# Optimization experiments

Hardware: AMD Instinct MI355X
Metric: run time of the kernel (lower is better)

Reference implementation:

```python
"""One hybrid decoder layer with parallel head groups (Hymba-style), plus a final RMSNorm.

Inputs:
  x (BATCH, SEQ, D_MODEL) residual stream, c (BATCH, D_MODEL) per-sequence conditioning vector,
  plus stacked per-layer weights with a leading DEPTH axis.
Output: (BATCH, SEQ, D_MODEL).

The mixer sub-layer has one combined input projection whose columns are split between
  group A: multi-head latent attention (low-rank q / kv, decoupled rotary key), dense causal,
           swept in 128-query blocks;
  group B: sliding-window (128) grouped-query attention with ALiBi and per-head sinks,
           computed on banded 128-blocks (own block + previous block).
Group outputs are concatenated and mixed by one output projection. The channel mixer is a
squared-ReLU MLP. Both sub-layers are pre-RMSNorm + adaLN shift/scale/gate from c.
"""
import jax, jax.numpy as jnp
from jax import lax

D_MODEL = 1024
BATCH = 8
SEQ = 2048
DEPTH = 1

MLA_HEADS = 8
MLA_NOPE = 64
MLA_ROPE = 32
MLA_V = 64
Q_LORA = 384
KV_LORA = 256
ROPE_THETA = 10000.0
SWA_HEADS = 8
SWA_KV_HEADS = 2
SWA_HEAD_DIM = 64
WINDOW = 128
Q_BLOCK = 128
D_FF = 4 * D_MODEL
EPS = 1e-6
MIX_WIDTH = MLA_HEADS * MLA_V + SWA_HEADS * SWA_HEAD_DIM
SWA_Q_COLS = SWA_HEADS * SWA_HEAD_DIM
SWA_KV_COLS = SWA_KV_HEADS * SWA_HEAD_DIM
IN_COLS = Q_LORA + KV_LORA + MLA_ROPE + SWA_Q_COLS + 2 * SWA_KV_COLS
N_MOD = 6


def rmsnorm(x, g):
    xf = x.astype(jnp.float32)
    y = xf * lax.rsqrt(jnp.mean(xf * xf, axis=-1, keepdims=True) + EPS)
    return (y * g.astype(jnp.float32)).astype(x.dtype)


def rope(x, pos):
    r = x.shape[-1]
    freqs = ROPE_THETA ** (-jnp.arange(0, r, 2, dtype=jnp.float32) / r)
    ang = pos[:, None] * freqs[None, :]
    cos = jnp.cos(ang)[None, :, None, :]
    sin = jnp.sin(ang)[None, :, None, :]
    xf = x.astype(jnp.float32)
    x1, x2 = xf[..., : r // 2], xf[..., r // 2:]
    out = jnp.concatenate([x1 * cos - x2 * sin, x1 * sin + x2 * cos], axis=-1)
    return out.astype(x.dtype)


def alibi_slopes(n):
    return jnp.asarray([2.0 ** (-8.0 * (h + 1) / n) for h in range(n)], dtype=jnp.float32)


def mla_group(q_lat, kv_lat, k_rope, g_qa, w_qb, g_kva, w_kvb):
    b, s, _ = q_lat.shape
    q = jnp.einsum('bsr,rhd->bshd', rmsnorm(q_lat, g_qa), w_qb)
    kv = jnp.einsum('bsr,rhd->bshd', rmsnorm(kv_lat, g_kva), w_kvb)
    pos = jnp.arange(s, dtype=jnp.float32)
    q_nope = q[..., :MLA_NOPE]
    q_pe = rope(q[..., MLA_NOPE:], pos)
    k_nope = kv[..., :MLA_NOPE]
    v = kv[..., MLA_NOPE:]
    k_pe = rope(k_rope[:, :, None, :], pos)[:, :, 0, :]
    scale = (MLA_NOPE + MLA_ROPE) ** -0.5
    nb = s // Q_BLOCK
    qn_b = q_nope.reshape(b, nb, Q_BLOCK, MLA_HEADS, MLA_NOPE).transpose(1, 0, 2, 3, 4)
    qp_b = q_pe.reshape(b, nb, Q_BLOCK, MLA_HEADS, MLA_ROPE).transpose(1, 0, 2, 3, 4)
    kpos = jnp.arange(s)

    def block(args):
        i, qn, qp = args
        sc = (jnp.einsum('bqhd,bkhd->bhqk', qn, k_nope).astype(jnp.float32)
              + jnp.einsum('bqhd,bkd->bhqk', qp, k_pe).astype(jnp.float32)) * scale
        qpos = i * Q_BLOCK + jnp.arange(Q_BLOCK)
        causal = kpos[None, :] <= qpos[:, None]
        sc = jnp.where(causal[None, None], sc, -jnp.inf)
        p = jax.nn.softmax(sc, axis=-1).astype(v.dtype)
        return jnp.einsum('bhqk,bkhd->bqhd', p, v)

    out = lax.map(block, (jnp.arange(nb), qn_b, qp_b))
    return out.transpose(1, 0, 2, 3, 4).reshape(b, s, MLA_HEADS * MLA_V)


def swa_group(q, k, v, sinks):
    b, s, _ = q.shape
    nb = s // Q_BLOCK
    grp = SWA_HEADS // SWA_KV_HEADS
    qb = q.reshape(b, nb, Q_BLOCK, SWA_KV_HEADS, grp, SWA_HEAD_DIM)
    kb = k.reshape(b, nb, Q_BLOCK, SWA_KV_HEADS, SWA_HEAD_DIM)
    vb = v.reshape(b, nb, Q_BLOCK, SWA_KV_HEADS, SWA_HEAD_DIM)
    zpad = jnp.zeros_like(kb[:, :1])
    kw = jnp.concatenate([jnp.concatenate([zpad, kb[:, :-1]], axis=1), kb], axis=2)
    vw = jnp.concatenate([jnp.concatenate([zpad, vb[:, :-1]], axis=1), vb], axis=2)
    sc = jnp.einsum('bnqkgd,bnjkd->bnkgqj', qb, kw).astype(jnp.float32) * (SWA_HEAD_DIM ** -0.5)
    qi = jnp.arange(Q_BLOCK)[:, None] + Q_BLOCK
    kj = jnp.arange(2 * Q_BLOCK)[None, :]
    dist = qi - kj
    blk = jnp.arange(nb)
    valid = ((dist >= 0) & (dist < WINDOW))[None] & ((blk[:, None, None] > 0) | (kj[None] >= Q_BLOCK))
    slopes = alibi_slopes(SWA_HEADS).reshape(SWA_KV_HEADS, grp)
    sc = sc - slopes[:, :, None, None] * dist.astype(jnp.float32)[None, None]
    sc = jnp.where(valid[None, :, None, None], sc, -jnp.inf)
    sink = jnp.broadcast_to(sinks.astype(jnp.float32).reshape(1, 1, SWA_KV_HEADS, grp, 1, 1),
                            sc.shape[:-1] + (1,))
    p = jax.nn.softmax(jnp.concatenate([sc, sink], axis=-1), axis=-1)[..., :-1]
    out = jnp.einsum('bnkgqj,bnjkd->bnqkgd', p.astype(v.dtype), vw)
    return out.reshape(b, s, SWA_Q_COLS)


def setup_inputs(seed: int = 0) -> dict:
    key = jax.random.key(seed)
    ks = jax.random.split(key, 20)
    n = jax.random.normal
    f32 = jnp.float32
    return {
        "x": n(ks[0], (BATCH, SEQ, D_MODEL), f32),
        "c": n(ks[1], (BATCH, D_MODEL), f32),
        "w_ada": n(ks[2], (DEPTH, D_MODEL, N_MOD * D_MODEL), f32) * D_MODEL ** -0.5,
        "b_ada": n(ks[3], (DEPTH, N_MOD * D_MODEL), f32) * 0.02,
        "norm_mix_g": 1.0 + 0.05 * n(ks[4], (DEPTH, D_MODEL), f32),
        "w_in": n(ks[5], (DEPTH, D_MODEL, IN_COLS), f32) * D_MODEL ** -0.5,
        "g_qa": 1.0 + 0.05 * n(ks[6], (DEPTH, Q_LORA), f32),
        "w_qb": n(ks[7], (DEPTH, Q_LORA, MLA_HEADS, MLA_NOPE + MLA_ROPE), f32) * Q_LORA ** -0.5,
        "g_kva": 1.0 + 0.05 * n(ks[8], (DEPTH, KV_LORA), f32),
        "w_kvb": n(ks[9], (DEPTH, KV_LORA, MLA_HEADS, MLA_NOPE + MLA_V), f32) * KV_LORA ** -0.5,
        "sinks": 0.5 * n(ks[10], (DEPTH, SWA_HEADS), f32),
        "w_o": n(ks[11], (DEPTH, MIX_WIDTH, D_MODEL), f32) * MIX_WIDTH ** -0.5,
        "norm_mlp_g": 1.0 + 0.05 * n(ks[12], (DEPTH, D_MODEL), f32),
        "w_up": n(ks[13], (DEPTH, D_MODEL, D_FF), f32) * D_MODEL ** -0.5,
        "w_down": n(ks[14], (DEPTH, D_FF, D_MODEL), f32) * D_FF ** -0.5,
        "final_g": 1.0 + 0.05 * n(ks[15], (D_MODEL,), f32),
    }


def reference(x, c, w_ada, b_ada, norm_mix_g, w_in, g_qa, w_qb, g_kva, w_kvb, sinks,
              w_o, norm_mlp_g, w_up, w_down, final_g):
    o1 = Q_LORA
    o2 = o1 + KV_LORA
    o3 = o2 + MLA_ROPE
    o4 = o3 + SWA_Q_COLS
    o5 = o4 + SWA_KV_COLS
    silu_c = jax.nn.silu(c)
    for l in range(DEPTH):
        mod = jnp.einsum('bd,de->be', silu_c, w_ada[l]) + b_ada[l]
        sh1, sc1, g1, sh2, sc2, g2 = jnp.split(mod[:, None, :], N_MOD, axis=-1)
        h = rmsnorm(x, norm_mix_g[l]) * (1.0 + sc1) + sh1
        proj = jnp.einsum('bsd,de->bse', h, w_in[l])
        y_mla = mla_group(proj[..., :o1], proj[..., o1:o2], proj[..., o2:o3],
                          g_qa[l], w_qb[l], g_kva[l], w_kvb[l])
        y_swa = swa_group(proj[..., o3:o4], proj[..., o4:o5], proj[..., o5:], sinks[l])
        mix = jnp.concatenate([y_mla, y_swa], axis=-1)
        x = x + g1 * jnp.einsum('bse,ed->bsd', mix, w_o[l])
        h = rmsnorm(x, norm_mlp_g[l]) * (1.0 + sc2) + sh2
        u = jnp.square(jax.nn.relu(jnp.einsum('bsd,df->bsf', h, w_up[l])))
        x = x + g2 * jnp.einsum('bsf,fd->bsd', u, w_down[l])
    return rmsnorm(x, final_g)
```

## Files before the change

kernel.hip:

```cpp
#include <hip/hip_runtime.h>
#include <hip/hip_cooperative_groups.h>
#include <cstdio>
#include <cstdint>
namespace cg = cooperative_groups;

#define LAS __attribute__((address_space(3)))
typedef unsigned short bf16_t;
typedef short bf16x8 __attribute__((ext_vector_type(8)));
typedef short s16x4 __attribute__((ext_vector_type(4)));
typedef float f32x4 __attribute__((ext_vector_type(4)));
typedef float f32x2 __attribute__((ext_vector_type(2)));
typedef float f32x16 __attribute__((ext_vector_type(16)));
typedef unsigned u32x4 __attribute__((ext_vector_type(4)));
typedef unsigned u32x2 __attribute__((ext_vector_type(2)));
typedef __bf16 bf2_t __attribute__((ext_vector_type(2)));

#ifndef MK_PER_PHASE
#define MK_PER_PHASE 0
#endif

constexpr int NB = 8, SEQ = 2048, DM = 1024, MT = NB * SEQ, FF = 4096;
constexpr int NPROJ = 1536, IN_COLS = 1440;
constexpr int QL = 384, KVL = 256;
constexpr int QW = 768, KVW = 1024;
constexpr float EPS = 1e-6f;
constexpr float LOG2E = 1.4426950408889634f;
constexpr float QSC_MLA = 0.10206207261596575f * LOG2E;
constexpr float QSC_SWA = 0.125f * LOG2E;

constexpr size_t MiB = 1u << 20;
constexpr size_t WS_MOD = 0, WS_SSQQ = 256 * 1024, WS_SSQKV = 320 * 1024, WS_BAR = 384 * 1024, WS_ZERO_BYTES = 400 * 1024;
constexpr size_t WS_ROPE = 1 * MiB;
constexpr size_t WS_WIN = 2 * MiB, WS_WQB = 5 * MiB, WS_WKVB = 6 * MiB, WS_WO = 7 * MiB, WS_WUP = 9 * MiB, WS_WDN = 17 * MiB;
constexpr size_t WS_H = 25 * MiB, WS_PROJ = 57 * MiB, WS_Q = 105 * MiB, WS_KN = 129 * MiB, WS_VTM = 145 * MiB, WS_VTS = 161 * MiB, WS_MIX = 165 * MiB;
constexpr size_t WS_U = 57 * MiB;
constexpr size_t WS_END = 197 * MiB;
constexpr int LDS_BYTES = 131072 + 256;

__device__ __forceinline__ unsigned pk2(float lo, float hi) { f32x2 v = {lo, hi}; bf2_t r = __builtin_convertvector(v, bf2_t); return __builtin_bit_cast(unsigned, r); }
__device__ __forceinline__ bf16_t f2bf(float f) { return (bf16_t)(pk2(f, 0.f) & 0xffffu); }
__device__ __forceinline__ float wave_sum(float v) {
#pragma unroll
    for (int o = 1; o < 64; o <<= 1) v += __shfl_xor(v, o);
    return v;
}

namespace pg8 {
constexpr int BM = 256, BK = 64, HALF = 128, HTB = HALF * BK * 2, STAGE_BYTES = 8 * HTB, NXCD = 8, WGM = 8;
__host__ __device__ __forceinline__ int lds_byte(int r, int c) { const int st = (r >> 4) * 2 + (c >> 5), rr = r & 15, cc = c & 31, ob = rr * 64 + cc * 2; return st * 1024 + (ob ^ (((ob >> 9) & 1) << 5)); }
__host__ __device__ __forceinline__ void stage_rc(int b, int& R, int& C) { const int st = b / 1024, sb = b % 1024, swz = sb ^ (((sb >> 9) & 1) << 5); R = (st >> 1) * 16 + swz / 64; C = (st & 1) * 32 + (swz % 64) / 2; }
__host__ __device__ __forceinline__ int perm32(int rho) { const int n = rho >> 4, i = rho & 15; return 8 * (i >> 2) + 4 * n + (i & 3); }

struct Unit { int pm, pn; };
struct Gemm { const bf16_t* A; const bf16_t* Bt; int M, N, K, lda; };

struct StaticOrder {
    int nM, nN, nwg, G, c;
    __device__ void init(int M, int N, int G_, int c_) { nM = M / BM; nN = N / BM; nwg = nM * nN; G = G_; c = c_; }
    __device__ bool next(int i, Unit& u) const {
        const long L = (long)i * G + c; if (L >= nwg) return false;
        int wgid = (int)L; { const int q = nwg / NXCD, r = nwg % NXCD, xcd = wgid % NXCD, off = wgid / NXCD; wgid = (xcd < r ? xcd * (q + 1) : r * (q + 1) + (xcd - r) * q) + off; }
        const int nig = WGM * nN, gid = wgid / nig, fm = gid * WGM, gsz = (nM - fm) < WGM ? (nM - fm) : WGM;
        u.pm = fm + ((wgid % nig) % gsz); u.pn = (wgid % nig) / gsz; return true;
    }
};

template <class Epi, bool ALIGN_EPI>
__device__ __forceinline__ void gemm_phase(LAS unsigned char* lds, const Gemm g, const StaticOrder& S, const Epi& E) {
    const int tid = threadIdx.x, wid = __builtin_amdgcn_readfirstlane(tid >> 6), lane = tid & 63, wr = wid >> 2, wc = wid & 3, fr = lane & 15, fq = lane >> 4;
    const int K = g.K, nt = K / BK, lda = g.lda;
    unsigned voffA[2], voffB[2];
#pragma unroll
    for (int i = 0; i < 2; ++i) { int R, C; stage_rc(tid * 16 + i * 8192, R, C); const int Rb = Epi::PERM ? ((R & ~31) + perm32(R & 31)) : R;
        voffA[i] = (unsigned)(R * lda + C) * 2u; voffB[i] = (unsigned)(Rb * K + C) * 2u; }
    const size_t kstep = (size_t)(BK * 2);
    const size_t hstepA = (size_t)HALF * lda * 2, hstepB = (size_t)HALF * K * 2;
    const size_t tstepA = 2 * hstepA, tstepB = 2 * hstepB;
    const unsigned ldsw = (unsigned)wid * 1024u;
    const int aoff = lds_byte(wr * 64 + fr, fq * 8), boff = lds_byte(wc * 32 + fr, fq * 8);
#define PG8_SA(b, h) (((b) * 2 + (h)) * HTB)
#define PG8_SB(b, h) ((4 + (b) * 2 + (h)) * HTB)
#define PG8_STAGE(bufoff, gbase, voff) do { _Pragma("unroll") for (int _i = 0; _i < 2; ++_i) \
        __builtin_amdgcn_global_load_lds((const unsigned*)((const char*)(gbase) + (voff)[_i]), (LAS unsigned*)(lds + (bufoff) + ldsw + _i * 8192), 16, 0, 0); } while (0)
#define PG8_LDA(dst, b, h) do { _Pragma("unroll") for (int m = 0; m < 4; ++m) _Pragma("unroll") for (int k = 0; k < 2; ++k) dst[m][k] = *(const LAS bf16x8*)(lds + PG8_SA(b, h) + aoff + m * 2048 + k * 1024); } while (0)
#define PG8_LDB(dst, b, h) do { _Pragma("unroll") for (int n = 0; n < 2; ++n) _Pragma("unroll") for (int k = 0; k < 2; ++k) dst[n][k] = *(const LAS bf16x8*)(lds + PG8_SB(b, h) + boff + n * 2048 + k * 1024); } while (0)
#define PG8_MMA(ai, bj, At, Bt) do { __builtin_amdgcn_s_setprio(1); _Pragma("unroll") for (int m = 0; m < 4; ++m) _Pragma("unroll") for (int n = 0; n < 2; ++n) _Pragma("unroll") for (int k = 0; k < 2; ++k) \
        acc[ai][bj][m][n] = __builtin_amdgcn_mfma_f32_16x16x32_bf16(Bt[n][k], At[m][k], acc[ai][bj][m][n], 0, 0, 0); __builtin_amdgcn_s_setprio(0); } while (0)
#define PG8_WAIT_V(n) asm volatile("s_waitcnt vmcnt(" #n ")" ::: "memory")
#define PG8_WAIT_L(n) asm volatile("s_waitcnt lgkmcnt(" #n ")" ::: "memory")
#define PG8_BAR __builtin_amdgcn_s_barrier()
#define PG8_SCHED __builtin_amdgcn_sched_barrier(0)
    Unit cur, nxt; int ui = 0;
    if (!S.next(0, cur)) return;
    f32x4 acc[2][2][4][2];
#pragma unroll
    for (int a = 0; a < 2; ++a)
#pragma unroll
        for (int b = 0; b < 2; ++b)
#pragma unroll
            for (int m = 0; m < 4; ++m)
#pragma unroll
                for (int n = 0; n < 2; ++n) acc[a][b][m][n] = (f32x4){0.f, 0.f, 0.f, 0.f};
    bf16x8 At[4][2], B0[2][2], B1[2][2];
    const char* cA = (const char*)g.A + (size_t)cur.pm * tstepA; const char* cB = (const char*)g.Bt + (size_t)cur.pn * tstepB;
    {
        PG8_STAGE(PG8_SB(0, 0), cB, voffB); PG8_STAGE(PG8_SB(0, 1), cB + hstepB, voffB); PG8_STAGE(PG8_SA(0, 0), cA, voffA); PG8_STAGE(PG8_SA(0, 1), cA + hstepA, voffA);
        if (wr == 1) PG8_BAR;
        PG8_WAIT_V(2); PG8_BAR;
        PG8_STAGE(PG8_SB(1, 0), cB + kstep, voffB); PG8_STAGE(PG8_SA(1, 0), cA + kstep, voffA); PG8_STAGE(PG8_SB(1, 1), cB + hstepB + kstep, voffB);
        PG8_WAIT_V(6); PG8_BAR;
    }
    for (;;) {
        const bool has_next = S.next(ui + 1, nxt);
        const char* nA = has_next ? (const char*)g.A + (size_t)nxt.pm * tstepA : cA; const char* nB = has_next ? (const char*)g.Bt + (size_t)nxt.pn * tstepB : cB;
#pragma unroll 1
        for (int t = 0; t < nt; t += 2) {
            const bool last = (t == nt - 2);
            const char* a1 = cA + (size_t)(t + 1) * kstep;
            const char* a2 = last ? nA : cA + (size_t)(t + 2) * kstep; const char* b2 = last ? nB : cB + (size_t)(t + 2) * kstep;
            const char* a3 = a2 + kstep; const char* b3 = b2 + kstep;
            PG8_LDB(B0, 0, 0); PG8_LDB(B1, 0, 1); PG8_SCHED; PG8_LDA(At, 0, 0); PG8_STAGE(PG8_SA(1, 1), a1 + hstepA, voffA);
            PG8_WAIT_V(8); PG8_WAIT_L(0); PG8_BAR; PG8_MMA(0, 0, At, B0); PG8_MMA(0, 1, At, B1); PG8_BAR; PG8_SCHED;
            PG8_LDA(At, 0, 1); PG8_STAGE(PG8_SB(0, 0), b2, voffB); PG8_STAGE(PG8_SB(0, 1), b2 + hstepB, voffB); PG8_STAGE(PG8_SA(0, 0), a2, voffA);
            PG8_WAIT_V(8); PG8_WAIT_L(0); PG8_BAR; PG8_MMA(1, 0, At, B0); PG8_MMA(1, 1, At, B1); PG8_BAR; PG8_SCHED;
            PG8_LDB(B0, 1, 0); PG8_LDB(B1, 1, 1); PG8_SCHED; PG8_LDA(At, 1, 0); PG8_STAGE(PG8_SA(0, 1), a2 + hstepA, voffA);
            PG8_WAIT_V(8); PG8_WAIT_L(0); PG8_BAR; PG8_MMA(0, 0, At, B0); PG8_MMA(0, 1, At, B1); PG8_BAR; PG8_SCHED;
            PG8_LDA(At, 1, 1); PG8_STAGE(PG8_SB(1, 0), b3, voffB); PG8_STAGE(PG8_SB(1, 1), b3 + hstepB, voffB); PG8_STAGE(PG8_SA(1, 0), a3, voffA);
            PG8_WAIT_V(8); PG8_WAIT_L(0); PG8_BAR; PG8_MMA(1, 0, At, B0); PG8_MMA(1, 1, At, B1); PG8_BAR; PG8_SCHED;
        }
        if constexpr (ALIGN_EPI) { if (wr == 0) PG8_BAR; }
        E(acc, cur, wr, wc, fr, fq);
        if (!has_next) break;
#pragma unroll
        for (int a = 0; a < 2; ++a)
#pragma unroll
            for (int b = 0; b < 2; ++b)
#pragma unroll
                for (int m = 0; m < 4; ++m)
#pragma unroll
                    for (int n = 0; n < 2; ++n) acc[a][b][m][n] = (f32x4){0.f, 0.f, 0.f, 0.f};
        cur = nxt; cA = nA; cB = nB; ++ui;
        if constexpr (ALIGN_EPI) { if (wr == 1) PG8_BAR; }
    }
    PG8_WAIT_V(0);
    if constexpr (!ALIGN_EPI) { if (wr == 0) PG8_BAR; }
    PG8_BAR;
#undef PG8_SA
#undef PG8_SB
#undef PG8_STAGE
#undef PG8_LDA
#undef PG8_LDB
#undef PG8_MMA
#undef PG8_WAIT_V
#undef PG8_WAIT_L
#undef PG8_BAR
#undef PG8_SCHED
}
}


struct EpiProj {
    static constexpr bool PERM = true;
    bf16_t* P; float* ssq_q; float* ssq_kv; const float* ropec; const float* ropes; bf16_t* vts;
    __device__ __forceinline__ void operator()(const f32x4 (&acc)[2][2][4][2], const pg8::Unit& u, int wr, int wc, int fr, int fq) const {
        const int row0 = u.pm * 256 + wr * 64 + fr;
#pragma unroll
        for (int bj = 0; bj < 2; ++bj) {
            const int cgp = u.pn * 2 + bj;
            const int col = cgp * 128 + wc * 32 + 8 * fq;
            const bool is_q = cgp < 3, is_kv = (cgp == 3 || cgp == 4), is_kpe = (cgp == 5 && wc == 0);
            const bool is_swaq = (cgp == 5 && wc >= 1) || (cgp >= 6 && cgp <= 8) || (cgp == 9 && wc == 0);
            const bool is_swav = (cgp == 10 && wc >= 1) || (cgp == 11 && wc == 0);
#pragma unroll
            for (int ai = 0; ai < 2; ++ai)
#pragma unroll
                for (int m = 0; m < 4; ++m) {
                    const int row = row0 + ai * 128 + m * 16;
                    f32x4 v0 = acc[ai][bj][m][0], v1 = acc[ai][bj][m][1];
                    if (is_q || is_kv) {
                        float s = (v0[0] * v0[0] + v0[1] * v0[1]) + (v0[2] * v0[2] + v0[3] * v0[3]) + (v1[0] * v1[0] + v1[1] * v1[1]) + (v1[2] * v1[2] + v1[3] * v1[3]);
                        s += __shfl_xor(s, 16); s += __shfl_xor(s, 32);
                        if (fq == 0) unsafeAtomicAdd((is_q ? ssq_q : ssq_kv) + row, s);
                    }
                    if (is_kpe) {
                        f32x4 p0, p1;
#pragma unroll
                        for (int j = 0; j < 4; ++j) { p0[j] = __shfl_xor(v0[j], 32); p1[j] = __shfl_xor(v1[j], 32); }
                        const int pos = row & (SEQ - 1), i0 = (8 * fq) & 15;
                        const f32x4 c0 = *(const f32x4*)(ropec + pos * 16 + i0), c1 = *(const f32x4*)(ropec + pos * 16 + i0 + 4);
                        const f32x4 s0 = *(const f32x4*)(ropes + pos * 16 + i0), s1 = *(const f32x4*)(ropes + pos * 16 + i0 + 4);
                        const float sg = fq < 2 ? -1.f : 1.f;
                        v0 = v0 * c0 + p0 * s0 * sg; v1 = v1 * c1 + p1 * s1 * sg;
                    }
                    if (is_swaq) { v0 = v0 * QSC_SWA; v1 = v1 * QSC_SWA; }
                    u32x4 w; w.x = pk2(v0[0], v0[1]); w.y = pk2(v0[2], v0[3]); w.z = pk2(v1[0], v1[1]); w.w = pk2(v1[2], v1[3]);
                    *(u32x4*)(P + (size_t)row * NPROJ + col) = w;
                    if (is_swav) {
                        const int d = col - 1312, kvh = d >> 6, dd = d & 63, b = row >> 11, s = row & (SEQ - 1);
                        bf16_t* base = vts + ((size_t)((b * 2 + kvh) * 64 + dd)) * SEQ + s;
                        base[0 * SEQ] = (bf16_t)(w.x & 0xffffu); base[1 * SEQ] = (bf16_t)(w.x >> 16);
                        base[2 * SEQ] = (bf16_t)(w.y & 0xffffu); base[3 * SEQ] = (bf16_t)(w.y >> 16);
                        base[4 * SEQ] = (bf16_t)(w.z & 0xffffu); base[5 * SEQ] = (bf16_t)(w.z >> 16);
                        base[6 * SEQ] = (bf16_t)(w.w & 0xffffu); base[7 * SEQ] = (bf16_t)(w.w >> 16);
                    }
                }
        }
    }
};
struct EpiQ {
    static constexpr bool PERM = false;
    bf16_t* Q; const float* ssq_q; const float* ropec; const float* ropes;
    __device__ __forceinline__ void operator()(const f32x4 (&acc)[2][2][4][2], const pg8::Unit& u, int wr, int wc, int fr, int fq) const {
        const int row0 = u.pm * 256 + wr * 64 + fr;
#pragma unroll
        for (int ai = 0; ai < 2; ++ai)
#pragma unroll
            for (int m = 0; m < 4; ++m) {
                const int row = row0 + ai * 128 + m * 16, pos = row & (SEQ - 1);
                const float rs = __builtin_amdgcn_rsqf(ssq_q[row] * (1.0f / QL) + EPS) * QSC_MLA;
#pragma unroll
                for (int bj = 0; bj < 2; ++bj) {
                    const int G = u.pn * 8 + bj * 4 + wc;
                    const bool isrope = (G % 3) == 2;
                    f32x4 x1 = acc[ai][bj][m][0] * rs, x2 = acc[ai][bj][m][1] * rs;
                    if (isrope) {
                        const f32x4 c = *(const f32x4*)(ropec + pos * 16 + 4 * fq), s = *(const f32x4*)(ropes + pos * 16 + 4 * fq);
                        const f32x4 o1 = x1 * c - x2 * s, o2 = x1 * s + x2 * c; x1 = o1; x2 = o2;
                    }
                    bf16_t* p = Q + (size_t)row * QW + G * 32 + 4 * fq;
                    u32x2 w1, w2; w1.x = pk2(x1[0], x1[1]); w1.y = pk2(x1[2], x1[3]); w2.x = pk2(x2[0], x2[1]); w2.y = pk2(x2[2], x2[3]);
                    *(u32x2*)p = w1; *(u32x2*)(p + 16) = w2;
                }
                asm volatile("" ::: "memory");
            }
    }
};
struct EpiKV {
    static constexpr bool PERM = false;
    bf16_t* KN; bf16_t* VT; const float* ssq_kv;
    __device__ __forceinline__ void operator()(const f32x4 (&acc)[2][2][4][2], const pg8::Unit& u, int wr, int wc, int fr, int fq) const {
        const int row0 = u.pm * 256 + wr * 64 + fr;
#pragma unroll
        for (int ai = 0; ai < 2; ++ai)
#pragma unroll
            for (int m = 0; m < 4; ++m) {
                const int row = row0 + ai * 128 + m * 16, b = row >> 11, s = row & (SEQ - 1);
                const float rs = __builtin_amdgcn_rsqf(ssq_kv[row] * (1.0f / KVL) + EPS);
#pragma unroll
                for (int bj = 0; bj < 2; ++bj) {
                    const int head = u.pn * 2 + bj;
                    const f32x4 x1 = acc[ai][bj][m][0] * rs, x2 = acc[ai][bj][m][1] * rs;
                    const unsigned a0 = pk2(x1[0], x1[1]), a1 = pk2(x1[2], x1[3]), b0 = pk2(x2[0], x2[1]), b1 = pk2(x2[2], x2[3]);
                    if (wc < 2) {
                        bf16_t* p = KN + (size_t)row * 512 + head * 64 + wc * 32 + 4 * fq;
                        *(u32x2*)p = (u32x2){a0, a1}; *(u32x2*)(p + 16) = (u32x2){b0, b1};
                    } else {
                        bf16_t* base = VT + ((size_t)((b * 8 + head) * 64 + (wc - 2) * 32 + 4 * fq)) * SEQ + s;
                        base[0 * SEQ] = (bf16_t)(a0 & 0xffffu); base[1 * SEQ] = (bf16_t)(a0 >> 16); base[2 * SEQ] = (bf16_t)(a1 & 0xffffu); base[3 * SEQ] = (bf16_t)(a1 >> 16);
                        base[16 * SEQ] = (bf16_t)(b0 & 0xffffu); base[17 * SEQ] = (bf16_t)(b0 >> 16); base[18 * SEQ] = (bf16_t)(b1 & 0xffffu); base[19 * SEQ] = (bf16_t)(b1 >> 16);
                    }
                }
                asm volatile("" ::: "memory");
            }
    }
};
struct EpiRes {
    static constexpr bool PERM = false;
    const float* base; float* out; const float* gate;
    __device__ __forceinline__ void operator()(const f32x4 (&acc)[2][2][4][2], const pg8::Unit& u, int wr, int wc, int fr, int fq) const {
        const int row0 = u.pm * 256 + wr * 64 + fr, b = u.pm >> 3;
#pragma unroll
        for (int bj = 0; bj < 2; ++bj)
#pragma unroll
            for (int n = 0; n < 2; ++n) {
                const int col = u.pn * 256 + bj * 128 + wc * 32 + n * 16 + 4 * fq;
                const f32x4 gv = *(const f32x4*)(gate + b * 6144 + col);
#pragma unroll
                for (int ai = 0; ai < 2; ++ai)
#pragma unroll
                    for (int m = 0; m < 4; ++m) {
                        const size_t off = (size_t)(row0 + ai * 128 + m * 16) * DM + col;
                        const f32x4 bs = *(const f32x4*)(base + off);
                        *(f32x4*)(out + off) = bs + gv * acc[ai][bj][m][n];
                    }
            }
    }
};
struct EpiUp {
    static constexpr bool PERM = true;
    bf16_t* U;
    __device__ __forceinline__ void operator()(const f32x4 (&acc)[2][2][4][2], const pg8::Unit& u, int wr, int wc, int fr, int fq) const {
        const int row0 = u.pm * 256 + wr * 64 + fr, col0 = u.pn * 256 + wc * 32 + 8 * fq;
#pragma unroll
        for (int ai = 0; ai < 2; ++ai)
#pragma unroll
            for (int m = 0; m < 4; ++m) {
                bf16_t* rowp = U + (size_t)(row0 + ai * 128 + m * 16) * FF + col0;
#pragma unroll
                for (int bj = 0; bj < 2; ++bj) {
                    f32x4 v0 = acc[ai][bj][m][0], v1 = acc[ai][bj][m][1];
#pragma unroll
                    for (int j = 0; j < 4; ++j) { const float a = fmaxf(v0[j], 0.f), c = fmaxf(v1[j], 0.f); v0[j] = a * a; v1[j] = c * c; }
                    u32x4 w; w.x = pk2(v0[0], v0[1]); w.y = pk2(v0[2], v0[3]); w.z = pk2(v1[0], v1[1]); w.w = pk2(v1[2], v1[3]);
                    *(u32x4*)(rowp + bj * 128) = w;
                }
            }
    }
};

constexpr int KSTR = 208, VSTR = 136, VOFF = 64 * KSTR;
template <int QKD, int MODE>
__device__ __forceinline__ void attn_unit(LAS unsigned char* lds, const bf16_t* Q, int ldq, const bf16_t* K1, int ldk1, const bf16_t* K2, int ldk2,
                                          const bf16_t* VT, bf16_t* O, int qpos0, int t_lo, int t_hi, float slope2, float sink2, int tid, int wid, int lane) {
    const int r = lane & 31, hi = lane >> 5;
    const int q0 = qpos0 + 32 * wid;
    constexpr int NKB = QKD / 16;
    bf16x8 qf[NKB];
#pragma unroll
    for (int kb = 0; kb < NKB; ++kb) qf[kb] = *(const bf16x8*)(Q + (size_t)(32 * wid + r) * ldq + 16 * kb + 8 * hi);
    f32x16 o0, o1;
#pragma unroll
    for (int i = 0; i < 16; ++i) { o0[i] = 0.f; o1[i] = 0.f; }
    float mrun = (MODE == 1) ? sink2 : -1e30f;
    float lsum = (MODE == 1) ? (hi == 0 ? 1.f : 0.f) : 0.f;
    const int key1 = tid >> 3, ch1 = tid & 7, key2 = (tid >> 2) & 63, ch2 = tid & 3;
    u32x4 kr, k2r, vr;
    kr = *(const u32x4*)(K1 + (size_t)(64 * t_lo + key1) * ldk1 + ch1 * 8);
    if (QKD == 96) { if (tid < 256) k2r = *(const u32x4*)(K2 + (size_t)(64 * t_lo + key2) * ldk2 + ch2 * 8); }
    vr = *(const u32x4*)(VT + (size_t)key1 * SEQ + 64 * t_lo + ch1 * 8);
    for (int t = t_lo; t <= t_hi; ++t) {
        __syncthreads();
        *(LAS u32x4*)(lds + key1 * KSTR + ch1 * 16) = kr;
        if (QKD == 96) { if (tid < 256) *(LAS u32x4*)(lds + key2 * KSTR + 128 + ch2 * 16) = k2r; }
        *(LAS u32x2*)(lds + VOFF + key1 * VSTR + ch1 * 16) = (u32x2){vr.x, vr.y};
        *(LAS u32x2*)(lds + VOFF + key1 * VSTR + ch1 * 16 + 8) = (u32x2){vr.z, vr.w};
        __syncthreads();
        if (t < t_hi) {
            kr = *(const u32x4*)(K1 + (size_t)(64 * (t + 1) + key1) * ldk1 + ch1 * 8);
            if (QKD == 96) { if (tid < 256) k2r = *(const u32x4*)(K2 + (size_t)(64 * (t + 1) + key2) * ldk2 + ch2 * 8); }
            vr = *(const u32x4*)(VT + (size_t)key1 * SEQ + 64 * (t + 1) + ch1 * 8);
        }
        const int k0 = 64 * t;
        const bool active = (MODE == 0) ? (k0 <= q0 + 31) : ((k0 + 63 >= q0 - 127) && (k0 <= q0 + 31));
        if (active) {
            f32x16 s[2];
#pragma unroll
            for (int sub = 0; sub < 2; ++sub) {
#pragma unroll
                for (int i = 0; i < 16; ++i) s[sub][i] = 0.f;
#pragma unroll
                for (int kb = 0; kb < NKB; ++kb) {
                    const bf16x8 kf = *(const LAS bf16x8*)(lds + (32 * sub + r) * KSTR + (16 * kb + 8 * hi) * 2);
                    s[sub] = __builtin_amdgcn_mfma_f32_32x32x16_bf16(kf, qf[kb], s[sub], 0, 0, 0);
                }
            }
            const int qp = q0 + r;
            if (MODE == 0) {
                if (k0 + 63 > q0) {
#pragma unroll
                    for (int sub = 0; sub < 2; ++sub)
#pragma unroll
                        for (int i = 0; i < 16; ++i) { const int key = k0 + 32 * sub + (i & 3) + 8 * (i >> 2) + 4 * hi; if (key > qp) s[sub][i] = -INFINITY; }
                }
            } else {
#pragma unroll
                for (int sub = 0; sub < 2; ++sub)
#pragma unroll
                    for (int i = 0; i < 16; ++i) { const int key = k0 + 32 * sub + (i & 3) + 8 * (i >> 2) + 4 * hi; const int dist = qp - key;
                        s[sub][i] = (dist < 0 || dist >= 128) ? -INFINITY : (s[sub][i] - slope2 * (float)dist); }
            }
            float mx = -INFINITY;
#pragma unroll
            for (int sub = 0; sub < 2; ++sub)
#pragma unroll
                for (int i = 0; i < 16; ++i) mx = fmaxf(mx, s[sub][i]);
            mx = fmaxf(mx, __shfl_xor(mx, 32));
            const float mn = fmaxf(mrun, mx);
            const float alpha = __builtin_amdgcn_exp2f(mrun - mn);
            mrun = mn;
            float psum = 0.f;
#pragma unroll
            for (int sub = 0; sub < 2; ++sub)
#pragma unroll
                for (int i = 0; i < 16; ++i) { const float p = __builtin_amdgcn_exp2f(s[sub][i] - mn); s[sub][i] = p; psum += p; }
            lsum = lsum * alpha + psum;
            o0 = o0 * alpha; o1 = o1 * alpha;
#pragma unroll
            for (int sub = 0; sub < 2; ++sub)
#pragma unroll
// ... 103 lines not shown
__device__ __forceinline__ XcdBarrier xcd_barrier_post(unsigned* bar, volatile LAS unsigned* st) {
    XcdBarrier b; b.bar = bar; b.x = xb_xcc_id(); b.st = st;
    if (threadIdx.x == 0) (void)xb_add(&bar[XB_XCNT(b.x)], 1u);
    return b;
}
__device__ __forceinline__ void xcd_barrier_complete(unsigned* bar, unsigned x, unsigned& nloc, unsigned& nx) {
    const unsigned G = gridDim.x * gridDim.y * gridDim.z;
    unsigned sum, cnt, mine, sp = 0u;
    for (;;) {
        sum = 0u; cnt = 0u; mine = 0u;
#pragma unroll
        for (unsigned j = 0; j < 16; ++j) { const unsigned c = xb_ld(&bar[XB_XCNT(j)]); sum += c; cnt += (c > 0u) ? 1u : 0u; mine = (j == x) ? c : mine; }
        if (sum == G) break;
        __builtin_amdgcn_s_sleep(1);
        if ((++sp & 255u) == 0u) { if (xb_ld(&bar[XB_TMO])) break; if (sp > XB_SPIN_CAP) { atomicAdd(&bar[XB_TMO], 1u); break; } }
    }
    nloc = mine > 0u ? mine : 1u; nx = cnt > 0u ? cnt : 1u;
}
__device__ __forceinline__ void xcd_barrier(const XcdBarrier& b) {
    asm volatile("s_waitcnt vmcnt(0)" ::: "memory");
    __syncthreads();
    if (threadIdx.x == 0) {
        unsigned* bar = b.bar;
        __builtin_amdgcn_s_waitcnt(0);
        unsigned nloc = b.st[0], nx = b.st[1];
        if (nloc == 0u) { xcd_barrier_complete(bar, b.x, nloc, nx); b.st[0] = nloc; b.st[1] = nx; }
        const unsigned old = xb_add(&bar[XB_XSUB(b.x)], 1u);
        const unsigned gen = old / nloc;
        if (old + 1u == (gen + 1u) * nloc) {
            __builtin_amdgcn_fence(__ATOMIC_RELEASE, "agent");
            asm volatile("s_waitcnt vmcnt(0)" ::: "memory");
            const unsigned og = xb_add(&bar[XB_TOP], 1u);
            const unsigned tg = og / nx;
            if (og + 1u == (tg + 1u) * nx) xb_add(&bar[XB_TOPGEN], 1u);
            else XB_SPIN(xb_ld(&bar[XB_TOPGEN]) == tg, bar);
            __builtin_amdgcn_fence(__ATOMIC_ACQUIRE, "agent");
            xb_add(&bar[XB_XGEN(b.x)], 1u);
            asm volatile("s_waitcnt vmcnt(0)" ::: "memory");
        } else {
            XB_SPIN(xb_ld(&bar[XB_XGEN(b.x)]) == gen, bar);
            __builtin_amdgcn_fence(__ATOMIC_ACQUIRE, "agent");
            asm volatile("s_waitcnt vmcnt(0)" ::: "memory");
        }
    }
    __syncthreads();
}

struct Args { const float* in[16]; float* out; unsigned char* ws; int ph_lo, ph_hi, pad0, pad1; };
constexpr int NPHASE = 10;

__global__ void __launch_bounds__(512, 2) fwd_megakernel(Args args) {
    extern __shared__ __attribute__((aligned(16))) unsigned char lds_raw[];
    LAS unsigned char* lds = (LAS unsigned char*)lds_raw;
    cg::grid_group grid = cg::this_grid();
    const int tid = threadIdx.x, lane = tid & 63, wave = __builtin_amdgcn_readfirstlane(tid >> 6);
    const int G = gridDim.x, bx = blockIdx.x;
    const int vcu = (G % 8 == 0) ? (bx % 8) * (G / 8) + bx / 8 : bx;
    const int gw = vcu * 8 + wave, NGW = G * 8;
    unsigned char* ws = args.ws;
    const float* x = args.in[0]; const float* cvec = args.in[1]; const float* w_ada = args.in[2]; const float* b_ada = args.in[3];
    const float* norm_mix_g = args.in[4]; const float* w_in = args.in[5]; const float* g_qa = args.in[6]; const float* w_qb = args.in[7];
    const float* g_kva = args.in[8]; const float* w_kvb = args.in[9]; const float* sinks = args.in[10]; const float* w_o = args.in[11];
    const float* norm_mlp_g = args.in[12]; const float* w_up = args.in[13]; const float* w_down = args.in[14]; const float* final_g = args.in[15];
    float* out = args.out;
    float* mod = (float*)(ws + WS_MOD); float* ssq_q = (float*)(ws + WS_SSQQ); float* ssq_kv = (float*)(ws + WS_SSQKV);
    float* ropec = (float*)(ws + WS_ROPE); float* ropes = ropec + SEQ * 16;
    bf16_t* win_t = (bf16_t*)(ws + WS_WIN); bf16_t* wqb_t = (bf16_t*)(ws + WS_WQB); bf16_t* wkvb_t = (bf16_t*)(ws + WS_WKVB);
    bf16_t* wo_t = (bf16_t*)(ws + WS_WO); bf16_t* wup_t = (bf16_t*)(ws + WS_WUP); bf16_t* wdn_t = (bf16_t*)(ws + WS_WDN);
    bf16_t* hbuf = (bf16_t*)(ws + WS_H); bf16_t* proj = (bf16_t*)(ws + WS_PROJ); bf16_t* qbuf = (bf16_t*)(ws + WS_Q); bf16_t* knope = (bf16_t*)(ws + WS_KN);
    bf16_t* vtm = (bf16_t*)(ws + WS_VTM); bf16_t* vts = (bf16_t*)(ws + WS_VTS); bf16_t* mix = (bf16_t*)(ws + WS_MIX); bf16_t* ubuf = (bf16_t*)(ws + WS_U);

    const int lo = args.ph_lo, hi = args.ph_hi;
    volatile LAS unsigned* bst = (volatile LAS unsigned*)(lds + 131072);
    if (tid < 2) bst[tid] = 0u;
    __syncthreads();
    XcdBarrier xbar; xbar.bar = (unsigned*)(ws + WS_BAR); xbar.x = 0; xbar.st = bst;
    if (hi - lo > 1) xbar = xcd_barrier_post((unsigned*)(ws + WS_BAR), bst);
    if (lo < 0) grid.sync();
#ifndef PH_MASK
#define PH_MASK 0x3ff
#endif
#define IN(k) (((PH_MASK >> (k)) & 1) && lo <= (k) && (k) < hi)
#define GSYNC() xcd_barrier(xbar)
#define SEAM(k) do { if (IN(k) && IN((k) + 1)) GSYNC(); } while (0)
#ifndef REPMASK
#define REPMASK 0
#endif
#ifndef REPN
#define REPN 3
#endif
#ifndef XSYNC
#define XSYNC 0
#endif
#define REP(k) for (int rep_ = 0; rep_ < (((REPMASK >> (k)) & 1) ? REPN : 1); ++rep_)

    if (IN(0)) {
        LAS float* scr = (LAS float*)(lds + wave * 16384);
        constexpr int I_MOD = 16 * 24, I_IN = 16 * 45, I_QB = 6 * 24, I_KVB = 4 * 32, I_O = 16 * 32, I_UP = 16 * 128, I_DN = 64 * 32;
        constexpr int NITEMS = I_MOD + I_IN + I_QB + I_KVB + I_O + I_UP + I_DN;
        for (int it = gw; it < NITEMS; it += NGW) {
            int r = it;
            if (r < I_MOD) { p0_mod_item(cvec, w_ada, b_ada, mod, scr, r, lane); continue; } r -= I_MOD;
            if (r < I_IN) { p0_transpose_item(w_in, DM, IN_COLS, win_t, nullptr, scr, r, lane); continue; } r -= I_IN;
            if (r < I_QB) { p0_transpose_item(w_qb, QL, QW, wqb_t, g_qa, scr, r, lane); continue; } r -= I_QB;
            if (r < I_KVB) { p0_transpose_item(w_kvb, KVL, KVW, wkvb_t, g_kva, scr, r, lane); continue; } r -= I_KVB;
            if (r < I_O) { p0_transpose_item(w_o, DM, DM, wo_t, nullptr, scr, r, lane); continue; } r -= I_O;
            if (r < I_UP) { p0_transpose_item(w_up, DM, FF, wup_t, nullptr, scr, r, lane); continue; } r -= I_UP;
            p0_transpose_item(w_down, FF, DM, wdn_t, nullptr, scr, r, lane);
        }
        const int gt = vcu * 512 + tid, NGT = G * 512;
        for (int i = gt; i < (NPROJ - IN_COLS) * DM / 8; i += NGT) ((u32x4*)(win_t + (size_t)IN_COLS * DM))[i] = (u32x4){0u, 0u, 0u, 0u};
        for (int i = gt; i < SEQ * 16; i += NGT) {
            const int pos = i >> 4, fi = i & 15;
            double f = (fi & 3) == 0 ? 1.0 : ((fi & 3) == 1 ? 0.5623413251903491 : ((fi & 3) == 2 ? 0.31622776601683794 : 0.1778279410038923));
            const int dec = fi >> 2; f *= (dec == 0 ? 1.0 : (dec == 1 ? 0.1 : (dec == 2 ? 0.01 : 0.001)));
            const float ang32 = (float)pos * (float)f;
            const double rev = (double)ang32 * 0.15915494309189535;
            const float fr = (float)(rev - __builtin_rint(rev));
            ropec[i] = __builtin_amdgcn_cosf(fr); ropes[i] = __builtin_amdgcn_sinf(fr);
        }
    }
    SEAM(0);
    for (int xs_ = 0; xs_ < XSYNC; ++xs_) GSYNC();
    REP(1) { if (rep_) GSYNC();
    if (IN(1)) {
        for (int m = gw; m < MT; m += NGW) { const int b = m >> 11;
            row_norm_mod(x + (size_t)m * DM, hbuf + (size_t)m * DM, norm_mix_g, mod + b * 6144 + 1024, mod + b * 6144, lane); }
    }
    }
    SEAM(1);
    if (IN(2)) {
        pg8::Gemm g{hbuf, win_t, MT, NPROJ, DM, DM}; pg8::StaticOrder S; S.init(MT, NPROJ, G, bx);
        EpiProj E{proj, ssq_q, ssq_kv, ropec, ropes, vts};
        pg8::gemm_phase<EpiProj, true>(lds, g, S, E);
    }
    SEAM(2);
    REP(3) { if (rep_) GSYNC();
    if (IN(3)) {
        { pg8::Gemm g{proj, wqb_t, MT, QW, QL, NPROJ}; pg8::StaticOrder S; S.init(MT, QW, G, bx);
          EpiQ E{qbuf, ssq_q, ropec, ropes}; pg8::gemm_phase<EpiQ, true>(lds, g, S, E); }
        { pg8::Gemm g{proj + QL, wkvb_t, MT, KVW, KVL, NPROJ}; pg8::StaticOrder S; S.init(MT, KVW, G, (bx + 64) % G);
          EpiKV E{knope, vtm, ssq_kv}; pg8::gemm_phase<EpiKV, true>(lds, g, S, E); }
    }
    }
    SEAM(3);
    REP(4) { if (rep_) GSYNC();
    if (IN(4)) {
        for (int it = vcu; it < 768; it += G) {
            if (it < 256) {
                const int b = it >> 5, h = (it >> 2) & 7, pp = it & 3;
#pragma unroll 1
                for (int k = 0; k < 2; ++k) {
                    const int qb = k == 0 ? 7 - pp : pp;
                    const size_t row0 = (size_t)b * SEQ + qb * 256;
                    attn_unit<96, 0>(lds, qbuf + row0 * QW + h * 96, QW, knope + (size_t)b * SEQ * 512 + h * 64, 512, proj + (size_t)b * SEQ * NPROJ + 640, NPROJ,
                                     vtm + (size_t)(b * 8 + h) * 64 * SEQ, mix + row0 * DM + h * 64, qb * 256, 0, 4 * qb + 3, 0.f, 0.f, tid, wave, lane);
                }
            } else {
                const int id = it - 256, b = id >> 6, hq = (id >> 3) & 7, qb = id & 7, kvh = hq >> 2;
                const size_t row0 = (size_t)b * SEQ + qb * 256;
                const float slope2 = exp2f(-(float)(hq + 1)) * LOG2E, sink2 = sinks[hq] * LOG2E;
                attn_unit<64, 1>(lds, proj + row0 * NPROJ + 672 + hq * 64, NPROJ, proj + (size_t)b * SEQ * NPROJ + 1184 + kvh * 64, NPROJ, nullptr, 0,
                                 vts + (size_t)(b * 2 + kvh) * 64 * SEQ, mix + row0 * DM + 512 + hq * 64, qb * 256, qb == 0 ? 0 : 4 * qb - 2, 4 * qb + 3, slope2, sink2, tid, wave, lane);
            }
        }
        __syncthreads();
    }
    }
    SEAM(4);
    REP(5) { if (rep_) GSYNC();
    if (IN(5)) {
        pg8::Gemm g{mix, wo_t, MT, DM, DM, DM}; pg8::StaticOrder S; S.init(MT, DM, G, bx);
        EpiRes E{x, out, mod + 2 * 1024};
        pg8::gemm_phase<EpiRes, true>(lds, g, S, E);
    }
    }
    SEAM(5);
    REP(6) { if (rep_) GSYNC();
    if (IN(6)) {
        for (int m = gw; m < MT; m += NGW) { const int b = m >> 11;
            row_norm_mod(out + (size_t)m * DM, hbuf + (size_t)m * DM, norm_mlp_g, mod + b * 6144 + 4 * 1024, mod + b * 6144 + 3 * 1024, lane); }
    }
    }
    SEAM(6);
    REP(7) { if (rep_) GSYNC();
    if (IN(7)) {
        pg8::Gemm g{hbuf, wup_t, MT, FF, DM, DM}; pg8::StaticOrder S; S.init(MT, FF, G, bx);
        EpiUp E{ubuf};
        pg8::gemm_phase<EpiUp, true>(lds, g, S, E);
    }
    }
    SEAM(7);
    if (IN(8)) {
        pg8::Gemm g{ubuf, wdn_t, MT, DM, FF, FF}; pg8::StaticOrder S; S.init(MT, DM, G, bx);
        EpiRes E{out, out, mod + 5 * 1024};
        pg8::gemm_phase<EpiRes, true>(lds, g, S, E);
    }
    SEAM(8);
    if (IN(9)) {
        for (int m = gw; m < MT; m += NGW) row_norm_final(out + (size_t)m * DM, out + (size_t)m * DM, final_g, lane);
    }
#undef IN
#undef SEAM
}

extern "C" void kernel_launch(void* const* d_in, const int* in_sizes, int n_in, void* d_out, int out_size, void* d_ws, size_t ws_size, hipStream_t stream) {
    static int grid = 0;
    if (grid == 0) {
        if (n_in != 16 || out_size != MT * DM || ws_size < WS_END) { fprintf(stderr, "kernel_launch: unexpected shapes (n_in %d out %d ws %zu)\n", n_in, out_size, ws_size); grid = -1; return; }
        int dev = 0, cus = 0, per_cu = 0;
        hipGetDevice(&dev);
        hipDeviceGetAttribute(&cus, hipDeviceAttributeMultiprocessorCount, dev);
        if (hipFuncSetAttribute((const void*)fwd_megakernel, hipFuncAttributeMaxDynamicSharedMemorySize, LDS_BYTES) != hipSuccess) { fprintf(stderr, "kernel_launch: hipFuncSetAttribute failed\n"); }
        if (hipOccupancyMaxActiveBlocksPerMultiprocessor(&per_cu, (const void*)fwd_megakernel, 512, LDS_BYTES) != hipSuccess || per_cu < 1) { fprintf(stderr, "kernel_launch: occupancy query says %d\n", per_cu); per_cu = 1; }
        (void)hipGetLastError();
        grid = cus * per_cu;
        if (grid > 256) grid = 256;
    }
    if (grid < 0) return;
    hipMemsetAsync((char*)d_ws, 0, WS_ZERO_BYTES, stream);
    Args a{};
    for (int i = 0; i < 16; ++i) a.in[i] = (const float*)d_in[i];
    a.out = (float*)d_out; a.ws = (unsigned char*)d_ws;
#if MK_PER_PHASE
    for (int p = 0; p < NPHASE; ++p) {
        a.ph_lo = p; a.ph_hi = p + 1;
        hipLaunchKernelGGL(fwd_megakernel, dim3(grid), dim3(512), LDS_BYTES, stream, a);
    }
#else
    a.ph_lo = 0; a.ph_hi = NPHASE;
    void* kargs[] = {&a};
    hipError_t e = hipLaunchCooperativeKernel((const void*)fwd_megakernel, dim3(grid), dim3(512), kargs, LDS_BYTES, stream);
    if (e != hipSuccess) fprintf(stderr, "cooperative launch failed: %s (grid %d)\n", hipGetErrorString(e), grid);
#endif
}
```

Measured before the change: 661.9 us.

## Fuse residual-add RMSNorm into Wo and down-proj GEMM epilogues via cross-WG row-panel exchange

The output-projection and down-projection GEMM epilogues now also compute the following RMSNorm. Each workgroup atomically accumulates per-row sums of squares into a workspace buffer, then spins on a per-row-panel counter until all four column tiles of the panel have reported. The separate row-norm phases and their grid-wide barriers are removed, which avoids re-reading the fp32 residual stream from memory. In exchange it needs exactly 256 co-resident workgroups and adds a spin-wait that could deadlock or stall if the tile schedule is uneven.

```diff
diff --git a/kernel.hip b/kernel.hip
--- a/kernel.hip
+++ b/kernel.hip
@@ -29,7 +29,7 @@
 constexpr float QSC_SWA = 0.125f * LOG2E;
 
 constexpr size_t MiB = 1u << 20;
-constexpr size_t WS_MOD = 0, WS_SSQQ = 256 * 1024, WS_SSQKV = 320 * 1024, WS_BAR = 384 * 1024, WS_ZERO_BYTES = 400 * 1024;
+constexpr size_t WS_MOD = 0, WS_SSQQ = 256 * 1024, WS_SSQKV = 320 * 1024, WS_BAR = 384 * 1024, WS_SSQX1 = 400 * 1024, WS_SSQX2 = 464 * 1024, WS_CNT = 528 * 1024, WS_ZERO_BYTES = 560 * 1024;
 constexpr size_t WS_ROPE = 1 * MiB;
 constexpr size_t WS_WIN = 2 * MiB, WS_WQB = 5 * MiB, WS_WKVB = 6 * MiB, WS_WO = 7 * MiB, WS_WUP = 9 * MiB, WS_WDN = 17 * MiB;
 constexpr size_t WS_H = 25 * MiB, WS_PROJ = 57 * MiB, WS_Q = 105 * MiB, WS_KN = 129 * MiB, WS_VTM = 145 * MiB, WS_VTS = 161 * MiB, WS_MIX = 165 * MiB;
@@ -129,7 +129,7 @@
             PG8_WAIT_V(8); PG8_WAIT_L(0); PG8_BAR; PG8_MMA(1, 0, At, B0); PG8_MMA(1, 1, At, B1); PG8_BAR; PG8_SCHED;
         }
         if constexpr (ALIGN_EPI) { if (wr == 0) PG8_BAR; }
-        E(acc, cur, wr, wc, fr, fq);
+        if constexpr (!Epi::AFTER_DRAIN) E(acc, cur, wr, wc, fr, fq);
         if (!has_next) break;
 #pragma unroll
         for (int a = 0; a < 2; ++a)
@@ -145,6 +145,7 @@
     PG8_WAIT_V(0);
     if constexpr (!ALIGN_EPI) { if (wr == 0) PG8_BAR; }
     PG8_BAR;
+    if constexpr (Epi::AFTER_DRAIN) E.fused(acc, cur, wr, wc, fr, fq);
 #undef PG8_SA
 #undef PG8_SB
 #undef PG8_STAGE
@@ -160,7 +161,7 @@
 
 
 struct EpiProj {
-    static constexpr bool PERM = true;
+    static constexpr bool PERM = true, AFTER_DRAIN = false;
     bf16_t* P; float* ssq_q; float* ssq_kv; const float* ropec; const float* ropes; bf16_t* vts;
     __device__ __forceinline__ void operator()(const f32x4 (&acc)[2][2][4][2], const pg8::Unit& u, int wr, int wc, int fr, int fq) const {
         const int row0 = u.pm * 256 + wr * 64 + fr;
@@ -208,7 +209,7 @@
     }
 };
 struct EpiQ {
-    static constexpr bool PERM = false;
+    static constexpr bool PERM = false, AFTER_DRAIN = false;
     bf16_t* Q; const float* ssq_q; const float* ropec; const float* ropes;
     __device__ __forceinline__ void operator()(const f32x4 (&acc)[2][2][4][2], const pg8::Unit& u, int wr, int wc, int fr, int fq) const {
         const int row0 = u.pm * 256 + wr * 64 + fr;
@@ -236,7 +237,7 @@
     }
 };
 struct EpiKV {
-    static constexpr bool PERM = false;
+    static constexpr bool PERM = false, AFTER_DRAIN = false;
     bf16_t* KN; bf16_t* VT; const float* ssq_kv;
     __device__ __forceinline__ void operator()(const f32x4 (&acc)[2][2][4][2], const pg8::Unit& u, int wr, int wc, int fr, int fq) const {
         const int row0 = u.pm * 256 + wr * 64 + fr;
@@ -265,7 +266,7 @@
     }
 };
 struct EpiRes {
-    static constexpr bool PERM = false;
+    static constexpr bool PERM = false, AFTER_DRAIN = false;
     const float* base; float* out; const float* gate;
     __device__ __forceinline__ void operator()(const f32x4 (&acc)[2][2][4][2], const pg8::Unit& u, int wr, int wc, int fr, int fq) const {
         const int row0 = u.pm * 256 + wr * 64 + fr, b = u.pm >> 3;
@@ -287,7 +288,7 @@
     }
 };
 struct EpiUp {
-    static constexpr bool PERM = true;
+    static constexpr bool PERM = true, AFTER_DRAIN = false;
     bf16_t* U;
     __device__ __forceinline__ void operator()(const f32x4 (&acc)[2][2][4][2], const pg8::Unit& u, int wr, int wc, int fr, int fq) const {
         const int row0 = u.pm * 256 + wr * 64 + fr, col0 = u.pn * 256 + wc * 32 + 8 * fq;
@@ -305,6 +306,145 @@
                     *(u32x4*)(rowp + bj * 128) = w;
                 }
             }
+    }
+};
+
+
+struct PanelX {
+    float* ssq; unsigned* cnt;
+    __device__ __forceinline__ void exchange(const f32x4 (&v)[2][2][4][2], const pg8::Unit& u, int wr, int fr, int fq) const {
+        const int row0 = u.pm * 256 + wr * 64 + fr;
+#pragma unroll
+        for (int ai = 0; ai < 2; ++ai)
+#pragma unroll
+            for (int m = 0; m < 4; ++m) {
+                float s = 0.f;
+#pragma unroll
+                for (int bj = 0; bj < 2; ++bj)
+#pragma unroll
+                    for (int n = 0; n < 2; ++n) { const f32x4 x = v[ai][bj][m][n]; s += (x[0] * x[0] + x[1] * x[1]) + (x[2] * x[2] + x[3] * x[3]); }
+                s += __shfl_xor(s, 16); s += __shfl_xor(s, 32);
+                if (fq == 0) unsafeAtomicAdd(ssq + row0 + ai * 128 + m * 16, s);
+            }
+        asm volatile("s_waitcnt vmcnt(0)" ::: "memory");
+        __syncthreads();
+        if (threadIdx.x == 0) {
+            unsigned* c = cnt + 64 * u.pm;
+            __builtin_amdgcn_fence(__ATOMIC_RELEASE, "agent");
+            __hip_atomic_fetch_add(c, 1u, __ATOMIC_RELAXED, __HIP_MEMORY_SCOPE_AGENT);
+            unsigned sp = 0;
+            while (__hip_atomic_load(c, __ATOMIC_RELAXED, __HIP_MEMORY_SCOPE_AGENT) < 4u) { __builtin_amdgcn_s_sleep(1); if (++sp > (1u << 22)) break; }
+            __builtin_amdgcn_fence(__ATOMIC_ACQUIRE, "agent");
+        }
+        __syncthreads();
+    }
+    __device__ __forceinline__ float rstd(int row) const { return __builtin_amdgcn_rsqf(__hip_atomic_load(ssq + row, __ATOMIC_RELAXED, __HIP_MEMORY_SCOPE_AGENT) * (1.0f / DM) + EPS); }
+};
+struct EpiResNorm {
+    static constexpr bool PERM = false, AFTER_DRAIN = true;
+    const float* base; float* out; bf16_t* H; const float* mod; const float* g; PanelX px;
+    __device__ __forceinline__ void fused(f32x4 (&acc)[2][2][4][2], const pg8::Unit& u, int wr, int wc, int fr, int fq) const {
+        const int row0 = u.pm * 256 + wr * 64 + fr, b = u.pm >> 3, col0 = u.pn * 256 + wc * 32 + 4 * fq;
+        const float* mb = mod + b * 6144 + col0;
+        {
+            f32x4 gv[2][2];
+#pragma unroll
+            for (int bj = 0; bj < 2; ++bj)
+#pragma unroll
+                for (int n = 0; n < 2; ++n) gv[bj][n] = *(const f32x4*)(mb + 2 * 1024 + bj * 128 + n * 16);
+#pragma unroll
+            for (int ai = 0; ai < 2; ++ai)
+#pragma unroll
+                for (int m = 0; m < 4; ++m) {
+                    const size_t off = (size_t)(row0 + ai * 128 + m * 16) * DM + col0;
+                    const float* bp = base + off; float* op = out + off;
+#pragma unroll
+                    for (int bj = 0; bj < 2; ++bj)
+#pragma unroll
+                        for (int n = 0; n < 2; ++n) {
+                            const f32x4 v = *(const f32x4*)(bp + bj * 128 + n * 16) + gv[bj][n] * acc[ai][bj][m][n];
+                            acc[ai][bj][m][n] = v; *(f32x4*)(op + bj * 128 + n * 16) = v;
+                        }
+                    if (m & 1) asm volatile("" ::: "memory");
+                }
+        }
+        px.exchange(acc, u, wr, fr, fq);
+        int row0b = row0; asm volatile("" : "+v"(row0b));
+        {
+            f32x4 gs[2][2], sh[2][2];
+#pragma unroll
+            for (int bj = 0; bj < 2; ++bj)
+#pragma unroll
+                for (int n = 0; n < 2; ++n) {
+                    gs[bj][n] = *(const f32x4*)(g + col0 + bj * 128 + n * 16) * (*(const f32x4*)(mb + 4 * 1024 + bj * 128 + n * 16) + 1.0f);
+                    sh[bj][n] = *(const f32x4*)(mb + 3 * 1024 + bj * 128 + n * 16);
+                }
+#pragma unroll
+            for (int ai = 0; ai < 2; ++ai)
+#pragma unroll
+                for (int m = 0; m < 4; ++m) {
+                    const int row = row0b + ai * 128 + m * 16;
+                    const float rs = px.rstd(row);
+                    bf16_t* hp = H + (size_t)row * DM + col0;
+#pragma unroll
+                    for (int bj = 0; bj < 2; ++bj)
+#pragma unroll
+                        for (int n = 0; n < 2; ++n) {
+                            const f32x4 y = acc[ai][bj][m][n] * rs * gs[bj][n] + sh[bj][n];
+                            *(u32x2*)(hp + bj * 128 + n * 16) = (u32x2){pk2(y[0], y[1]), pk2(y[2], y[3])};
+                        }
+                    if (m & 1) asm volatile("" ::: "memory");
+                }
+        }
+    }
+};
+struct EpiResFinal {
+    static constexpr bool PERM = false, AFTER_DRAIN = true;
+    float* out; const float* mod; const float* fg; PanelX px;
+    __device__ __forceinline__ void fused(f32x4 (&acc)[2][2][4][2], const pg8::Unit& u, int wr, int wc, int fr, int fq) const {
+        const int row0 = u.pm * 256 + wr * 64 + fr, b = u.pm >> 3, col0 = u.pn * 256 + wc * 32 + 4 * fq;
+        const float* mb = mod + b * 6144 + col0;
+        {
+            f32x4 gv[2][2];
+#pragma unroll
+            for (int bj = 0; bj < 2; ++bj)
+#pragma unroll
+                for (int n = 0; n < 2; ++n) gv[bj][n] = *(const f32x4*)(mb + 5 * 1024 + bj * 128 + n * 16);
+#pragma unroll
+            for (int ai = 0; ai < 2; ++ai)
+#pragma unroll
+                for (int m = 0; m < 4; ++m) {
+                    const float* bp = out + (size_t)(row0 + ai * 128 + m * 16) * DM + col0;
+#pragma unroll
+                    for (int bj = 0; bj < 2; ++bj)
+#pragma unroll
+                        for (int n = 0; n < 2; ++n) acc[ai][bj][m][n] = *(const f32x4*)(bp + bj * 128 + n * 16) + gv[bj][n] * acc[ai][bj][m][n];
+                    asm volatile("" : "+v"(acc[ai][0][m][0]), "+v"(acc[ai][0][m][1]), "+v"(acc[ai][1][m][0]), "+v"(acc[ai][1][m][1]));
+                    if (m & 1) asm volatile("" ::: "memory");
+                }
+        }
+        px.exchange(acc, u, wr, fr, fq);
+        int row0b = row0; asm volatile("" : "+v"(row0b));
+        {
+            f32x4 fgv[2][2];
+#pragma unroll
+            for (int bj = 0; bj < 2; ++bj)
+#pragma unroll
+                for (int n = 0; n < 2; ++n) fgv[bj][n] = *(const f32x4*)(fg + col0 + bj * 128 + n * 16);
+#pragma unroll
+            for (int ai = 0; ai < 2; ++ai)
+#pragma unroll
+                for (int m = 0; m < 4; ++m) {
+                    const int row = row0b + ai * 128 + m * 16;
+                    const float rs = px.rstd(row);
+                    float* op = out + (size_t)row * DM + col0;
+#pragma unroll
+                    for (int bj = 0; bj < 2; ++bj)
+#pragma unroll
+                        for (int n = 0; n < 2; ++n) *(f32x4*)(op + bj * 128 + n * 16) = acc[ai][bj][m][n] * rs * fgv[bj][n];
+                    if (m & 1) asm volatile("" ::: "memory");
+                }
+        }
     }
 };
 
@@ -574,7 +714,8 @@
 #endif
 #define IN(k) (((PH_MASK >> (k)) & 1) && lo <= (k) && (k) < hi)
 #define GSYNC() xcd_barrier(xbar)
-#define SEAM(k) do { if (IN(k) && IN((k) + 1)) GSYNC(); } while (0)
+#define SEAM2(k, k2) do { if (IN(k) && IN(k2)) GSYNC(); } while (0)
+#define SEAM(k) SEAM2(k, (k) + 1)
 #ifndef REPMASK
 #define REPMASK 0
 #endif
@@ -660,21 +801,12 @@
     }
     }
     SEAM(4);
-    REP(5) { if (rep_) GSYNC();
     if (IN(5)) {
         pg8::Gemm g{mix, wo_t, MT, DM, DM, DM}; pg8::StaticOrder S; S.init(MT, DM, G, bx);
-        EpiRes E{x, out, mod + 2 * 1024};
-        pg8::gemm_phase<EpiRes, true>(lds, g, S, E);
-    }
-    }
-    SEAM(5);
-    REP(6) { if (rep_) GSYNC();
-    if (IN(6)) {
-        for (int m = gw; m < MT; m += NGW) { const int b = m >> 11;
-            row_norm_mod(out + (size_t)m * DM, hbuf + (size_t)m * DM, norm_mlp_g, mod + b * 6144 + 4 * 1024, mod + b * 6144 + 3 * 1024, lane); }
-    }
-    }
-    SEAM(6);
+        EpiResNorm E{x, out, hbuf, mod, norm_mlp_g, PanelX{(float*)(ws + WS_SSQX1), (unsigned*)(ws + WS_CNT)}};
+        pg8::gemm_phase<EpiResNorm, false>(lds, g, S, E);
+    }
+    SEAM2(5, 7);
     REP(7) { if (rep_) GSYNC();
     if (IN(7)) {
         pg8::Gemm g{hbuf, wup_t, MT, FF, DM, DM}; pg8::StaticOrder S; S.init(MT, FF, G, bx);
@@ -685,12 +817,8 @@
     SEAM(7);
     if (IN(8)) {
         pg8::Gemm g{ubuf, wdn_t, MT, DM, FF, FF}; pg8::StaticOrder S; S.init(MT, DM, G, bx);
-        EpiRes E{out, out, mod + 5 * 1024};
-        pg8::gemm_phase<EpiRes, true>(lds, g, S, E);
-    }
-    SEAM(8);
-    if (IN(9)) {
-        for (int m = gw; m < MT; m += NGW) row_norm_final(out + (size_t)m * DM, out + (size_t)m * DM, final_g, lane);
+        EpiResFinal E{out, mod, final_g, PanelX{(float*)(ws + WS_SSQX2), (unsigned*)(ws + WS_CNT) + 64 * 64}};
+        pg8::gemm_phase<EpiResFinal, false>(lds, g, S, E);
     }
 #undef IN
 #undef SEAM
@@ -707,7 +835,7 @@
         if (hipOccupancyMaxActiveBlocksPerMultiprocessor(&per_cu, (const void*)fwd_megakernel, 512, LDS_BYTES) != hipSuccess || per_cu < 1) { fprintf(stderr, "kernel_launch: occupancy query says %d\n", per_cu); per_cu = 1; }
         (void)hipGetLastError();
         grid = cus * per_cu;
-        if (grid > 256) grid = 256;
+        if (grid != 256) { fprintf(stderr, "kernel_launch: this kernel needs exactly 256 co-resident workgroups (one per CU), got %d\n", grid); grid = -1; return; }
     }
     if (grid < 0) return;
     hipMemsetAsync((char*)d_ws, 0, WS_ZERO_BYTES, stream);
```

After: 622.4 us. 6.0% less time.
